# Kernel tuning notes

Hardware: AMD Instinct MI355X
Metric: run time of the kernel (lower is better)

## Reference

```python
"""One inference step of a hybrid decoder layer stack (Hymba-style parallel head groups).

Each layer: RMSNorm -> single combined input projection whose columns are partitioned
between two parallel head groups reading the same normalised input:
  A) Griffin RG-LRU recurrent group (12 heads x 128): gelu gate branch * RG-LRU(conv4(x_a))
  B) short gated convolution group (8 channel groups x 128): B * conv3(C * v)
Each group output gets a per-head RMSNorm; the outputs are concatenated and sent through
ONE output projection, added to the residual. Then RMSNorm -> gated MLP whose gate branch
passes a causal depthwise width-3 convolution before GeLU (ConvFFN), residual add.
A final RMSNorm closes the trunk. 16 learned meta tokens are prepended to prompt sequences.

Inputs:
  x_prompt        (BATCH, SEQ, D_MODEL)
  x_sample        (DEC_BATCH, DEC_SEQ, D_MODEL)
  state_lru_h     (DEPTH, DEC_BATCH, D_A)              RG-LRU hidden state
  state_lru_conv  (DEPTH, DEC_BATCH, CONV_A-1, D_A)    last 3 pre-conv rows of RG-LRU branch
  state_sconv     (DEPTH, DEC_BATCH, CONV_B-1, D_B)    last 2 rows of C*v (short-conv input)
  state_ffn_conv  (DEPTH, DEC_BATCH, CONV_F-1, D_FF)   last 2 up-projected gate rows of ConvFFN
  meta_tokens     (N_META, D_MODEL)
  per-layer weights stacked on a leading DEPTH axis, g_final (D_MODEL,)

Output tuple:
  y_prompt            (BATCH, SEQ, D_MODEL)
  y_sample            (DEC_BATCH, DEC_SEQ, D_MODEL)
  new_p_lru_h         (DEPTH, BATCH, D_A)
  new_p_lru_conv      (DEPTH, BATCH, CONV_A-1, D_A)
  new_p_sconv         (DEPTH, BATCH, CONV_B-1, D_B)
  new_p_ffn_conv      (DEPTH, BATCH, CONV_F-1, D_FF)
  new_s_lru_h         (DEPTH, DEC_BATCH, D_A)
  new_s_lru_conv      (DEPTH, DEC_BATCH, CONV_A-1, D_A)
  new_s_sconv         (DEPTH, DEC_BATCH, CONV_B-1, D_B)
  new_s_ffn_conv      (DEPTH, DEC_BATCH, CONV_F-1, D_FF)
"""
import jax, jax.numpy as jnp
from jax import lax

D_MODEL = 2048
BATCH = 4
SEQ = 2048
DEPTH = 1
DEC_BATCH = 128
DEC_SEQ = 8

N_META = 16
D_A = 1536
LRU_BLOCK = 128
N_LRU_BLOCKS = D_A // LRU_BLOCK
CONV_A = 4
LRU_C = 8.0
D_B = 1024
N_SC_GROUPS = 8
CONV_B = 3
D_MIX = D_A + D_B
D_IN = 2 * D_A + 3 * D_B
D_FF = 3 * D_MODEL
CONV_F = 3
EPS = 1e-6


def rmsnorm(x, g):
    xf = x.astype(jnp.float32)
    ms = jnp.mean(xf * xf, axis=-1, keepdims=True)
    return (xf * lax.rsqrt(ms + EPS) * g.astype(jnp.float32)).astype(x.dtype)


def group_rmsnorm(y, g, n_groups):
    shp = y.shape
    yf = y.astype(jnp.float32).reshape(shp[:-1] + (n_groups, shp[-1] // n_groups))
    ms = jnp.mean(yf * yf, axis=-1, keepdims=True)
    yn = (yf * lax.rsqrt(ms + EPS)).reshape(shp)
    return (yn * g.astype(jnp.float32)).astype(y.dtype)


def causal_dwconv(x, buf, w):
    width = w.shape[0]
    t_len = x.shape[1]
    xp = jnp.concatenate([buf.astype(x.dtype), x], axis=1)
    w = w.astype(x.dtype)
    y = xp[:, 0:t_len] * w[0]
    for k in range(1, width):
        y = y + xp[:, k:k + t_len] * w[k]
    return y, xp[:, t_len:]


def rg_lru(x, h0, w_gate_a, b_gate_a, w_gate_x, b_gate_x, lam):
    bsz, t_len, _ = x.shape
    xf = x.astype(jnp.float32)
    xb = xf.reshape(bsz, t_len, N_LRU_BLOCKS, LRU_BLOCK)
    r = jax.nn.sigmoid(jnp.einsum("btnk,nkj->btnj", xb, w_gate_a.astype(jnp.float32)).reshape(bsz, t_len, D_A)
                       + b_gate_a.astype(jnp.float32))
    i = jax.nn.sigmoid(jnp.einsum("btnk,nkj->btnj", xb, w_gate_x.astype(jnp.float32)).reshape(bsz, t_len, D_A)
                       + b_gate_x.astype(jnp.float32))
    log_a = -LRU_C * r * jax.nn.softplus(-lam.astype(jnp.float32))
    a = jnp.exp(log_a)
    u = jnp.sqrt(-jnp.expm1(2.0 * log_a)) * (i * xf)

    def step(h, au):
        a_t, u_t = au
        h = a_t * h + u_t
        return h, h

    h_last, hs = lax.scan(step, h0.astype(jnp.float32),
                          (jnp.swapaxes(a, 0, 1), jnp.swapaxes(u, 0, 1)))
    return jnp.swapaxes(hs, 0, 1), h_last


def hybrid_layer(x, st_h, st_rconv, st_sconv, st_fconv,
                 g_mix, w_in, conv_a_w, conv_a_b, w_gate_a, b_gate_a, w_gate_x, b_gate_x,
                 lru_lambda, conv_b_w, g_out_a, g_out_b, w_o, g_ffn, w_up, conv_f_w,
                 conv_f_b, w_down):
    xn = rmsnorm(x, g_mix)
    z = jnp.einsum("btd,de->bte", xn, w_in)
    xa, ga, gb, gc, vb = jnp.split(z, [D_A, 2 * D_A, 2 * D_A + D_B, 2 * D_A + 2 * D_B], axis=-1)
    xa_c, new_rconv = causal_dwconv(xa, st_rconv, conv_a_w)
    xa_c = xa_c + conv_a_b
    hs, new_h = rg_lru(xa_c, st_h, w_gate_a, b_gate_a, w_gate_x, b_gate_x, lru_lambda)
    y_a = jax.nn.gelu(ga) * hs.astype(x.dtype)
    u = gc * vb
    uc, new_sconv = causal_dwconv(u, st_sconv, conv_b_w)
    y_b = gb * uc
    y_mix = jnp.concatenate([group_rmsnorm(y_a, g_out_a, N_LRU_BLOCKS),
                             group_rmsnorm(y_b, g_out_b, N_SC_GROUPS)], axis=-1)
    x = x + jnp.einsum("bte,ed->btd", y_mix, w_o)
    xn2 = rmsnorm(x, g_ffn)
    up = jnp.einsum("btd,df->btf", xn2, w_up)
    gate, val = jnp.split(up, [D_FF], axis=-1)
    gate_c, new_fconv = causal_dwconv(gate, st_fconv, conv_f_w)
    hid = jax.nn.gelu(gate_c + conv_f_b) * val
    x = x + jnp.einsum("btf,fd->btd", hid, w_down)
    return x, new_h, new_rconv, new_sconv, new_fconv


def setup_inputs(seed: int = 0) -> dict:
    key = jax.random.key(seed)
    ks = jax.random.split(key, 32)
    f32 = jnp.float32
    L = DEPTH

    def nrm(k, shape, scale):
        return jax.random.normal(k, shape, f32) * scale

    a0 = jax.random.uniform(ks[15], (L, D_A), f32, 0.9, 0.999)
    return {
        "x_prompt": nrm(ks[0], (BATCH, SEQ, D_MODEL), 1.0),
        "x_sample": nrm(ks[1], (DEC_BATCH, DEC_SEQ, D_MODEL), 1.0),
        "state_lru_h": nrm(ks[2], (L, DEC_BATCH, D_A), 0.5),
        "state_lru_conv": nrm(ks[3], (L, DEC_BATCH, CONV_A - 1, D_A), 1.0),
        "state_sconv": nrm(ks[4], (L, DEC_BATCH, CONV_B - 1, D_B), 1.0),
        "state_ffn_conv": nrm(ks[5], (L, DEC_BATCH, CONV_F - 1, D_FF), 1.0),
        "meta_tokens": nrm(ks[6], (N_META, D_MODEL), 1.0),
        "g_mix": 1.0 + nrm(ks[7], (L, D_MODEL), 0.02),
        "w_in": nrm(ks[8], (L, D_MODEL, D_IN), D_MODEL ** -0.5),
        "conv_a_w": nrm(ks[9], (L, CONV_A, D_A), CONV_A ** -0.5),
        "conv_a_b": nrm(ks[10], (L, D_A), 0.02),
        "w_gate_a": nrm(ks[11], (L, N_LRU_BLOCKS, LRU_BLOCK, LRU_BLOCK), LRU_BLOCK ** -0.5),
        "b_gate_a": nrm(ks[12], (L, D_A), 0.02),
        "w_gate_x": nrm(ks[13], (L, N_LRU_BLOCKS, LRU_BLOCK, LRU_BLOCK), LRU_BLOCK ** -0.5),
        "b_gate_x": nrm(ks[14], (L, D_A), 0.02),
        "lru_lambda": jnp.log(a0) - jnp.log1p(-a0),
        "conv_b_w": nrm(ks[16], (L, CONV_B, D_B), CONV_B ** -0.5),
        "g_out_a": 1.0 + nrm(ks[17], (L, D_A), 0.02),
        "g_out_b": 1.0 + nrm(ks[18], (L, D_B), 0.02),
        "w_o": nrm(ks[19], (L, D_MIX, D_MODEL), D_MIX ** -0.5),
        "g_ffn": 1.0 + nrm(ks[20], (L, D_MODEL), 0.02),
        "w_up": nrm(ks[21], (L, D_MODEL, 2 * D_FF), D_MODEL ** -0.5),
        "conv_f_w": nrm(ks[22], (L, CONV_F, D_FF), CONV_F ** -0.5),
        "conv_f_b": nrm(ks[23], (L, D_FF), 0.02),
        "w_down": nrm(ks[24], (L, D_FF, D_MODEL), D_FF ** -0.5),
        "g_final": 1.0 + nrm(ks[25], (D_MODEL,), 0.02),
    }


def reference(x_prompt, x_sample, state_lru_h, state_lru_conv, state_sconv, state_ffn_conv,
              meta_tokens, g_mix, w_in, conv_a_w, conv_a_b, w_gate_a, b_gate_a, w_gate_x,
              b_gate_x, lru_lambda, conv_b_w, g_out_a, g_out_b, w_o, g_ffn, w_up, conv_f_w,
              conv_f_b, w_down, g_final):
    dt = x_prompt.dtype
    meta = jnp.broadcast_to(meta_tokens.astype(dt)[None], (BATCH, N_META, D_MODEL))
    xp = jnp.concatenate([meta, x_prompt], axis=1)
    xs = x_sample
    zero_h = jnp.zeros((BATCH, D_A), jnp.float32)
    zero_rconv = jnp.zeros((BATCH, CONV_A - 1, D_A), dt)
    zero_sconv = jnp.zeros((BATCH, CONV_B - 1, D_B), dt)
    zero_fconv = jnp.zeros((BATCH, CONV_F - 1, D_FF), dt)

    p_h, p_rc, p_sc, p_fc = [], [], [], []
    s_h, s_rc, s_sc, s_fc = [], [], [], []
    for l in range(DEPTH):
        lw = (g_mix[l], w_in[l], conv_a_w[l], conv_a_b[l], w_gate_a[l], b_gate_a[l],
              w_gate_x[l], b_gate_x[l], lru_lambda[l], conv_b_w[l], g_out_a[l], g_out_b[l],
              w_o[l], g_ffn[l], w_up[l], conv_f_w[l], conv_f_b[l], w_down[l])
        xp, h1, rc1, sc1, fc1 = hybrid_layer(xp, zero_h, zero_rconv, zero_sconv, zero_fconv, *lw)
        xs, h2, rc2, sc2, fc2 = hybrid_layer(xs, state_lru_h[l], state_lru_conv[l],
                                             state_sconv[l], state_ffn_conv[l], *lw)
        p_h.append(h1); p_rc.append(rc1); p_sc.append(sc1); p_fc.append(fc1)
        s_h.append(h2); s_rc.append(rc2); s_sc.append(sc2); s_fc.append(fc2)

    y_prompt = rmsnorm(xp, g_final)[:, N_META:]
    y_sample = rmsnorm(xs, g_final)
    return (y_prompt, y_sample,
            jnp.stack(p_h), jnp.stack(p_rc), jnp.stack(p_sc), jnp.stack(p_fc),
            jnp.stack(s_h), jnp.stack(s_rc), jnp.stack(s_sc), jnp.stack(s_fc))
```

## Files before the change

### kernel.hip

```cpp
#include <hip/hip_runtime.h>
#include <cstdio>

#ifndef REP_MASK
#define REP_MASK 0x00
#endif
#ifndef MK_N_LAUNCHES
#define MK_N_LAUNCHES 1
#endif

#define LAS __attribute__((address_space(3)))
#define CAS __attribute__((address_space(4)))
typedef unsigned short bf16_t;
typedef short bf16x8 __attribute__((ext_vector_type(8)));
typedef float f32x4 __attribute__((ext_vector_type(4)));
typedef unsigned u32x4 __attribute__((ext_vector_type(4)));
typedef unsigned u32x2 __attribute__((ext_vector_type(2)));

constexpr int D = 2048, NMETA = 16, SEQ = 2048, TP = SEQ + NMETA, NB = 4, MPR = NB * TP;
constexpr int NS = 128, TS = 8, MSR = NS * TS, M = MPR + MSR;
constexpr int MP = 9472;
constexpr int DA = 1536, DB = 1024, DIN = 6144, DMIX = 2560, DFF = 6144, NH = 12;
constexpr float EPS = 1e-6f;
constexpr int NCH = 33;
constexpr size_t O_YP = 0, O_YS = O_YP + (size_t)NB * SEQ * D, O_PH = O_YS + (size_t)MSR * D, O_PRC = O_PH + NB * DA,
                 O_PSC = O_PRC + NB * 3 * DA, O_PFC = O_PSC + NB * 2 * DB, O_SH = O_PFC + NB * 2 * DFF, O_SRC = O_SH + NS * DA,
                 O_SSC = O_SRC + (size_t)NS * 3 * DA, O_SFC = O_SSC + (size_t)NS * 2 * DB, O_END = O_SFC + (size_t)NS * 2 * DFF;
constexpr size_t MiB = 1u << 20;
constexpr int CW_TK6 = 4096, CTL_WORDS = 4096 + 128 * 64;
constexpr int P6_SPLIT = 4, P4_SPLIT = 4, CW_TK4 = CW_TK6 + 64 * 64;
constexpr int GRID = 256;
constexpr size_t WS_WIN = 1 * MiB;
constexpr size_t WS_WO = WS_WIN + (size_t)DIN * D * 2;
constexpr size_t WS_WUP = WS_WO + (size_t)D * DMIX * 2;
constexpr size_t WS_WDN = WS_WUP + (size_t)2 * DFF * D * 2;
constexpr size_t WS_WG = WS_WDN + (size_t)D * DFF * 2;
constexpr size_t WS_XB = WS_WG + (size_t)2 * NH * 128 * 128 * 2;
constexpr size_t XB_ROWS = 9600;
constexpr size_t WS_Z = WS_XB + XB_ROWS * D * 2;
constexpr size_t WS_YM = WS_Z + (size_t)MP * DIN * 2;
constexpr size_t WS_RS1 = WS_YM + (size_t)MP * DMIX * 2;
constexpr size_t WS_SSQ = WS_RS1 + (size_t)MP * 4;
constexpr size_t WS_TOT = WS_SSQ + (size_t)MP * 32 * 4;
constexpr size_t WS_END = WS_TOT + (size_t)NB * NCH * DA * 2 * 4;

struct Params;
typedef const CAS Params& PRef;
struct Params {
    const float *x_prompt, *x_sample, *st_h, *st_rc, *st_sc, *st_fc, *meta, *g_mix, *w_in, *conv_a_w, *conv_a_b, *w_gate_a, *b_gate_a,
        *w_gate_x, *b_gate_x, *lam, *conv_b_w, *g_out_a, *g_out_b, *w_o, *g_ffn, *w_up, *conv_f_w, *conv_f_b, *w_down, *g_final;
    float* out; unsigned char* ws; int ph_lo, ph_hi;
};

__device__ __forceinline__ unsigned cvt_pk_bf16(float lo, float hi) { unsigned r; asm volatile("v_cvt_pk_bf16_f32 %0, %1, %2" : "=v"(r) : "v"(lo), "v"(hi)); return r; }
__device__ __forceinline__ float bf_lo(unsigned w) { return __builtin_bit_cast(float, w << 16); }
__device__ __forceinline__ float bf_hi(unsigned w) { return __builtin_bit_cast(float, w & 0xffff0000u); }
__device__ __forceinline__ void unpack8(const u32x4 w, float (&f)[8]) { f[0] = bf_lo(w.x); f[1] = bf_hi(w.x); f[2] = bf_lo(w.y); f[3] = bf_hi(w.y); f[4] = bf_lo(w.z); f[5] = bf_hi(w.z); f[6] = bf_lo(w.w); f[7] = bf_hi(w.w); }
__device__ __forceinline__ u32x4 pack8(const float (&f)[8]) { u32x4 w; w.x = cvt_pk_bf16(f[0], f[1]); w.y = cvt_pk_bf16(f[2], f[3]); w.z = cvt_pk_bf16(f[4], f[5]); w.w = cvt_pk_bf16(f[6], f[7]); return w; }
__device__ __forceinline__ float wave_sum(float v) {
#pragma unroll
    for (int o = 1; o < 64; o <<= 1) v += __shfl_xor(v, o);
    return v;
}
__device__ __forceinline__ float sum16(float v) {
    v += __shfl_xor(v, 1); v += __shfl_xor(v, 2); v += __shfl_xor(v, 4); v += __shfl_xor(v, 8); return v;
}
__device__ __forceinline__ float sigmoidf_(float x) { return __builtin_amdgcn_rcpf(1.0f + __expf(-x)); }
__device__ __forceinline__ float gelu_tanh(float x) {
    const float t = x * (1.0f + 0.044715f * x * x) * (-2.0f * 0.7978845608028654f * 1.4426950408889634f);
    return x * __builtin_amdgcn_rcpf(1.0f + __builtin_amdgcn_exp2f(t));
}
__device__ __forceinline__ int opaque_tid() { int t = threadIdx.x; asm volatile("" : "+v"(t)); return t; }
template <int CTRL> __device__ __forceinline__ float dppf(float old, float src) {
    return __builtin_bit_cast(float, __builtin_amdgcn_update_dpp(__builtin_bit_cast(int, old), __builtin_bit_cast(int, src), CTRL, 0xF, 0xF, false));
}
__device__ __forceinline__ void row_decode(int r, int& is_s, int& seq, int& t) {
    if (r < MPR) { seq = (r >= TP) + (r >= 2 * TP) + (r >= 3 * TP); t = r - seq * TP; is_s = 0; }
    else { const int q = r - MPR; seq = q >> 3; t = q & 7; is_s = 1; }
}
__device__ __forceinline__ const float* x_row_ptr(const float* xp, const float* xs, const float* meta, int r) {
    int is_s, seq, t; row_decode(r, is_s, seq, t);
    if (is_s) return xs + (size_t)(r - MPR) * D;
    return t < NMETA ? meta + (size_t)t * D : xp + ((size_t)seq * SEQ + (t - NMETA)) * D;
}
__device__ __forceinline__ float* y_row_ptr(float* out, int r) {
    if (r >= M) return nullptr;
    int is_s, seq, t; row_decode(r, is_s, seq, t);
    if (is_s) return out + O_YS + (size_t)(r - MPR) * D;
    return t < NMETA ? nullptr : out + O_YP + ((size_t)seq * SEQ + (t - NMETA)) * D;
}

namespace pg8 {
constexpr int BM = 256, BK = 64, HALF = 128, HTB = HALF * BK * 2, STAGE_BYTES = 8 * HTB, NXCD = 8, WGM = 2;
__host__ __device__ __forceinline__ int lds_byte(int r, int c) { const int st = (r >> 4) * 2 + (c >> 5), rr = r & 15, cc = c & 31, ob = rr * 64 + cc * 2; return st * 1024 + (ob ^ (((ob >> 9) & 1) << 5)); }
__host__ __device__ __forceinline__ void stage_rc(int b, int& R, int& C) { const int st = b / 1024, sb = b % 1024, swz = sb ^ (((sb >> 9) & 1) << 5); R = (st >> 1) * 16 + swz / 64; C = (st & 1) * 32 + (swz % 64) / 2; }
struct Unit { int pm, pn, kb, nk, piece, lu, idx; };
struct Gemm { const bf16_t* A; const bf16_t* Bt; int nM, nN, K; size_t a_tstep, a_hstep; };
struct StaticOrder {
    int nM, nN, nwg, G, c, nt, split, nfull, nleft, limit = 1 << 20, first = 0;
    __device__ __forceinline__ void init(int nM_, int nN_, int G_, int c_, int nt_, int split_) { nM = nM_; nN = nN_; nwg = nM * nN; G = G_; c = c_; nt = nt_; nfull = (nwg / G) * G; nleft = nwg - nfull;
        split = (split_ > 1 && nleft > 0 && nleft * split_ <= G && (nt / split_) * split_ == nt && ((nt / split_) & 1) == 0) ? split_ : 1; }
    __device__ __forceinline__ void map(int L, Unit& u) const {
        int wgid = L; { const int q = nwg / NXCD, r = nwg % NXCD, xcd = wgid % NXCD, off = wgid / NXCD; wgid = (xcd < r ? xcd * (q + 1) : r * (q + 1) + (xcd - r) * q) + off; }
        const int nig = WGM * nN, gid = wgid / nig, rem = wgid - gid * nig, fm = gid * WGM, glast = nM % WGM;
        if (nM - fm >= WGM || glast == 0) { u.pm = fm + (rem & (WGM - 1)); u.pn = rem / WGM; }
        else { u.pm = fm + rem % glast; u.pn = rem / glast; }
    }
    __device__ __forceinline__ bool next(int i, Unit& u) const {
        u.kb = 0; u.nk = nt; u.piece = -1; u.lu = 0; u.idx = i;
        i += first; if (i >= limit) return false;
        const long L = (long)i * G + c;
        if (L < nfull || split == 1) { if (L >= nwg) return false; map((int)L, u); return true; }
// ... 121 lines not shown
    PG8_WAIT_V(0);
    if constexpr (!ALIGN_EPI) { if (wr == 0) PG8_BAR; }
    PG8_BAR;
    if constexpr (Epi::SPLIT) {
    if (cur.piece >= 0 && !dry) {
        float* slab0 = slabs + (size_t)cur.lu * (8 * 4 * 8192);
        {
            const __amdgpu_buffer_rsrc_t rs = __builtin_amdgcn_make_buffer_rsrc((void*)slab0, (short)0, 8 * 4 * 32768, 0x00020000);
#pragma unroll
            for (int a = 0; a < 2; ++a)
#pragma unroll
                for (int m = 0; m < 4; ++m) {
                    const int gq = a * 4 + m;
                    if ((gq >> 1) != cur.piece) {
#pragma unroll
                        for (int b = 0; b < 2; ++b)
#pragma unroll
                            for (int n = 0; n < 2; ++n) __builtin_amdgcn_raw_buffer_store_b128(__builtin_bit_cast(u32x4, acc[a][b][m][n]), rs, (gq * 4 + cur.piece) * 32768 + (b * 2 + n) * 8192 + tid * 16, 0, 16);
                    }
                }
        }
        asm volatile("s_waitcnt vmcnt(0)" ::: "memory");
        __syncthreads();
        if (tid == 0) {
            __hip_atomic_fetch_add(tickets + 64 * cur.lu, 1u, __ATOMIC_RELAXED, __HIP_MEMORY_SCOPE_AGENT);
            unsigned sp = 0;
            while (__hip_atomic_load(tickets + 64 * cur.lu, __ATOMIC_RELAXED, __HIP_MEMORY_SCOPE_AGENT) < 4u) { __builtin_amdgcn_s_sleep(2); if (++sp > (1u << 20)) break; }
            __builtin_amdgcn_fence(__ATOMIC_ACQUIRE, "agent"); asm volatile("s_waitcnt vmcnt(0)" ::: "memory");
        }
        __syncthreads();
        switch (cur.piece) {
            case 0: reduce_rowgroup<0, 0, 0>(acc, slab0, tid); reduce_rowgroup<0, 0, 1>(acc, slab0, tid); break;
            case 1: reduce_rowgroup<1, 0, 2>(acc, slab0, tid); reduce_rowgroup<1, 0, 3>(acc, slab0, tid); break;
            case 2: reduce_rowgroup<2, 1, 0>(acc, slab0, tid); reduce_rowgroup<2, 1, 1>(acc, slab0, tid); break;
            default: reduce_rowgroup<3, 1, 2>(acc, slab0, tid); reduce_rowgroup<3, 1, 3>(acc, slab0, tid); break;
        }
        E(acc, cur, wr, wc, fr, fq, 3u << (2 * cur.piece));
    }
    }
#undef PG8_SA
#undef PG8_SB
#undef PG8_STAGE
#undef PG8_LDA
#undef PG8_LDB
#undef PG8_MMA
#undef PG8_WAIT_V
#undef PG8_WAIT_L
#undef PG8_BAR
#undef PG8_SCHED
}
}

typedef f32x4 Acc[2][2][4][2];

struct EpiZ {
    static constexpr bool SPLIT = false;
    const float* rstd1; bf16_t* z; float* out;
    __device__ __forceinline__ void operator()(const Acc& acc, const pg8::Unit& u, int wr, int wc, int fr, int fq) const {
        asm volatile("" : "+v"(fr), "+v"(fq));
        const int col0 = u.pn * 256 + wc * 32 + 8 * fq;
#pragma unroll
        for (int ai = 0; ai < 2; ++ai)
#pragma unroll
            for (int m = 0; m < 4; ++m) {
                const int r = u.pm * 256 + ai * 128 + wr * 64 + m * 16 + fr;
                if (r < M) {
                    const float rs = rstd1[r];
                    int is_s, seq, t; row_decode(r, is_s, seq, t);
                    float* so = nullptr;
                    if (u.pn < 6) { if (is_s) { if (t >= TS - 3) so = out + O_SRC + ((size_t)seq * 3 + (t - (TS - 3))) * DA; } else { if (t >= TP - 3) so = out + O_PRC + ((size_t)seq * 3 + (t - (TP - 3))) * DA; } }
#pragma unroll
                    for (int bj = 0; bj < 2; ++bj) {
                        const f32x4 v0 = acc[ai][bj][m][0] * rs, v1 = acc[ai][bj][m][1] * rs;
                        u32x4 w; w.x = cvt_pk_bf16(v0[0], v0[1]); w.y = cvt_pk_bf16(v0[2], v0[3]); w.z = cvt_pk_bf16(v1[0], v1[1]); w.w = cvt_pk_bf16(v1[2], v1[3]);
                        *(u32x4*)(z + (size_t)r * DIN + col0 + bj * 128) = w;
                        if (so) { *(f32x4*)(so + col0 + bj * 128) = v0; *(f32x4*)(so + col0 + bj * 128 + 4) = v1; }
                    }
                }
            }
    }
};
struct EpiX1 {
    static constexpr bool SPLIT = true;
    const float *xp, *xs, *meta; float* out; bf16_t* x1b; float* ssq;
    __device__ __forceinline__ void operator()(const Acc& acc, const pg8::Unit& u, int wr, int wc, int fr, int fq, unsigned gmask = 0xffu) const {
        asm volatile("" : "+v"(fr), "+v"(fq));
        const int col0 = u.pn * 256 + wc * 32 + 8 * fq;
#pragma unroll
        for (int ai = 0; ai < 2; ++ai) {
            if (!((gmask >> (ai * 4)) & 0xfu)) continue;
            f32x4 xv[4][2][2];
#pragma unroll
            for (int m = 0; m < 4; ++m) {
                const int r = u.pm * 256 + ai * 128 + wr * 64 + m * 16 + fr;
                const float* xr = x_row_ptr(xp, xs, meta, r < M ? r : 0) + col0;
#pragma unroll
                for (int bj = 0; bj < 2; ++bj) { xv[m][bj][0] = *(const f32x4*)(xr + bj * 128); xv[m][bj][1] = *(const f32x4*)(xr + bj * 128 + 4); }
            }
#pragma unroll
            for (int m = 0; m < 4; ++m) {
                if (!((gmask >> (ai * 4 + m)) & 1u)) continue;
                const int r = u.pm * 256 + ai * 128 + wr * 64 + m * 16 + fr;
                const bool valid = r < M;
                float* yd = y_row_ptr(out, r);
                float ss = 0.f;
#pragma unroll
                for (int bj = 0; bj < 2; ++bj) {
                    const int c = col0 + bj * 128;
                    const f32x4 v0 = acc[ai][bj][m][0] + xv[m][bj][0], v1 = acc[ai][bj][m][1] + xv[m][bj][1];
                    ss += (v0[0] * v0[0] + v0[1] * v0[1]) + (v0[2] * v0[2] + v0[3] * v0[3]) + (v1[0] * v1[0] + v1[1] * v1[1]) + (v1[2] * v1[2] + v1[3] * v1[3]);
                    if (yd) { *(f32x4*)(yd + c) = v0; *(f32x4*)(yd + c + 4) = v1; }
                    if (valid) { u32x4 w; w.x = cvt_pk_bf16(v0[0], v0[1]); w.y = cvt_pk_bf16(v0[2], v0[3]); w.z = cvt_pk_bf16(v1[0], v1[1]); w.w = cvt_pk_bf16(v1[2], v1[3]);
                        *(u32x4*)(x1b + (size_t)r * D + c) = w; }
                }
                ss += __shfl_xor(ss, 16); ss += __shfl_xor(ss, 32);
                if (valid && fq == 0) ssq[(size_t)r * 32 + u.pn * 4 + wc] = ss;
            }
        }
    }
};
struct EpiOut {
    static constexpr bool SPLIT = true;
    float* out;
    __device__ __forceinline__ void operator()(const Acc& acc, const pg8::Unit& u, int wr, int wc, int fr, int fq, unsigned gmask = 0xffu) const {
        asm volatile("" : "+v"(fr), "+v"(fq));
        const int col0 = u.pn * 256 + wc * 32 + 8 * fq;
#pragma unroll
        for (int ai = 0; ai < 2; ++ai) {
            if (!((gmask >> (ai * 4)) & 0xfu)) continue;
            f32x4 xv[4][2][2];
#pragma unroll
            for (int m = 0; m < 4; ++m) {
                const int r = u.pm * 256 + ai * 128 + wr * 64 + m * 16 + fr;
                const float* yd = y_row_ptr(out, r); const float* ys = (yd ? yd : out) + col0;
#pragma unroll
                for (int bj = 0; bj < 2; ++bj) { xv[m][bj][0] = *(const f32x4*)(ys + bj * 128); xv[m][bj][1] = *(const f32x4*)(ys + bj * 128 + 4); }
            }
#pragma unroll
            for (int m = 0; m < 4; ++m) {
                if (!((gmask >> (ai * 4 + m)) & 1u)) continue;
                const int r = u.pm * 256 + ai * 128 + wr * 64 + m * 16 + fr;
                float* yd = y_row_ptr(out, r);
                if (yd) {
#pragma unroll
                    for (int bj = 0; bj < 2; ++bj) {
                        const int c = col0 + bj * 128;
                        *(f32x4*)(yd + c) = acc[ai][bj][m][0] + xv[m][bj][0]; *(f32x4*)(yd + c + 4) = acc[ai][bj][m][1] + xv[m][bj][1];
                    }
                }
            }
        }
    }
};
struct EpiFFN {
    static constexpr bool SPLIT = false;
    const float *cw, *cb, *st_fc; bf16_t* hid; float* out; const LAS float* rstab;
    __device__ __forceinline__ void operator()(Acc& acc, const pg8::Unit& u, int wr, int wc, int fr, int fq) const {
        asm volatile("" : "+v"(fr), "+v"(fq));
        const int gbase = 252 * u.pm - 2 + 126 * wr;
        const int f0 = 128 * u.pn + 32 * wc + 8 * fq;
        const f32x4 w0a = *(const f32x4*)(cw + f0), w0b = *(const f32x4*)(cw + f0 + 4);
        const f32x4 w1a = *(const f32x4*)(cw + DFF + f0), w1b = *(const f32x4*)(cw + DFF + f0 + 4);
        const f32x4 w2a = *(const f32x4*)(cw + 2 * DFF + f0), w2b = *(const f32x4*)(cw + 2 * DFF + f0 + 4);
        const f32x4 bba = *(const f32x4*)(cb + f0), bbb = *(const f32x4*)(cb + f0 + 4);
        const LAS float* rt = rstab + u.idx * 256 + wr * 128 + fr;
#pragma unroll
        for (int ai = 0; ai < 2; ++ai)
#pragma unroll
            for (int m = 0; m < 4; ++m) {
                const float rs = rt[64 * ai + 16 * m];
#pragma unroll
                for (int bj = 0; bj < 2; ++bj)
#pragma unroll
                    for (int n = 0; n < 2; ++n) acc[ai][bj][m][n] *= rs;
            }
        const bool has_samples = 252 * u.pm + 252 > MPR;
#pragma unroll
        for (int ai = 0; ai < 2; ++ai)
#pragma unroll
            for (int m = 0; m < 4; ++m) {
                const int j = 64 * ai + 16 * m + fr, r = gbase + j;
                const bool valid = (j >= 2) && (r < M);
                const f32x4 c0 = acc[ai][0][m][0], c1 = acc[ai][0][m][1];
                const int pai = (m == 0) ? (ai == 0 ? 0 : ai - 1) : ai, pm_ = (m == 0) ? (ai == 0 ? 0 : 3) : m - 1;
                const f32x4 q0 = acc[pai][0][pm_][0], q1 = acc[pai][0][pm_][1];
                f32x4 p1a, p1b, p2a, p2b;
#pragma unroll
                for (int e = 0; e < 4; ++e) {
                    p1a[e] = dppf<0x111>(dppf<0x121>(0.f, q0[e]), c0[e]); p1b[e] = dppf<0x111>(dppf<0x121>(0.f, q1[e]), c1[e]);
                    p2a[e] = dppf<0x112>(dppf<0x122>(0.f, q0[e]), c0[e]); p2b[e] = dppf<0x112>(dppf<0x122>(0.f, q1[e]), c1[e]);
                }
                int is_s, seq, t; row_decode(valid ? r : 0, is_s, seq, t);
                if (!has_samples) {
                    const f32x4 zz = (f32x4){0.f, 0.f, 0.f, 0.f};
                    if (t == 0) { p1a = zz; p1b = zz; }
                    if (t < 2) { p2a = zz; p2b = zz; }
                } else if (valid && t < 2) {
                    f32x4 s0a = (f32x4){0.f, 0.f, 0.f, 0.f}, s0b = s0a, s1a = s0a, s1b = s0a;
                    if (is_s) { const float* sp = st_fc + (size_t)seq * 2 * DFF + f0; s0a = *(const f32x4*)sp; s0b = *(const f32x4*)(sp + 4); s1a = *(const f32x4*)(sp + DFF); s1b = *(const f32x4*)(sp + DFF + 4); }
                    if (t == 0) { p1a = s1a; p1b = s1b; p2a = s0a; p2b = s0b; } else { p2a = s1a; p2b = s1b; }
                }
                const f32x4 ga = w0a * p2a + w1a * p1a + w2a * c0 + bba, gb = w0b * p2b + w1b * p1b + w2b * c1 + bbb;
                const f32x4 va = acc[ai][1][m][0], vb = acc[ai][1][m][1];
                if (valid) {
                    u32x4 w;
                    w.x = cvt_pk_bf16(gelu_tanh(ga[0]) * va[0], gelu_tanh(ga[1]) * va[1]); w.y = cvt_pk_bf16(gelu_tanh(ga[2]) * va[2], gelu_tanh(ga[3]) * va[3]);
                    w.z = cvt_pk_bf16(gelu_tanh(gb[0]) * vb[0], gelu_tanh(gb[1]) * vb[1]); w.w = cvt_pk_bf16(gelu_tanh(gb[2]) * vb[2], gelu_tanh(gb[3]) * vb[3]);
                    *(u32x4*)(hid + (size_t)r * DFF + f0) = w;
                    const int T = is_s ? TS : TP;
                    if (t >= T - 2) { float* so = out + (is_s ? O_SFC : O_PFC) + ((size_t)seq * 2 + (t - (T - 2))) * DFF + f0; *(f32x4*)so = c0; *(f32x4*)(so + 4) = c1; }
                }
                if (m & 1) __builtin_amdgcn_sched_barrier(0);
            }
    }
};
__device__ __forceinline__ void ffn_rstd_table(const float* ssq, LAS float* tab, const pg8::StaticOrder& S) {
    const int tid = opaque_tid(), q = tid >> 1, half = tid & 1;
    pg8::Unit u;
    for (int i = 0; S.next(i, u); ++i) {
        int r = 252 * u.pm - 2 + 126 * (q >> 7) + (q & 127); r = r < 0 ? 0 : (r >= M ? M - 1 : r);
        const float* sp = ssq + (size_t)r * 32 + 16 * half;
        const f32x4 a = *(const f32x4*)sp, b = *(const f32x4*)(sp + 4), c = *(const f32x4*)(sp + 8), d = *(const f32x4*)(sp + 12);
        float sm = (((a[0] + a[1]) + (a[2] + a[3])) + ((b[0] + b[1]) + (b[2] + b[3]))) + (((c[0] + c[1]) + (c[2] + c[3])) + ((d[0] + d[1]) + (d[2] + d[3])));
        sm += __shfl_xor(sm, 1);
        if (half == 0) tab[i * 256 + q] = __builtin_amdgcn_rsqf(sm * (1.0f / D) + EPS);
    }
}

struct EpiProbe {
    static constexpr bool SPLIT = false;
// ... 295 lines not shown
            for (int e = 0; e < 8; ++e) {
                const int nb = 2 * ks + (e >> 2), rg = e & 3;
                const float rr = __builtin_amdgcn_rcpf(1.0f + __builtin_amdgcn_exp2f(__builtin_fmaf(aa[nb][rg], -1.4426950408889634f, e < 4 ? bga0[rg] : bga1[rg])));
                const float ii = __builtin_amdgcn_rcpf(1.0f + __builtin_amdgcn_exp2f(__builtin_fmaf(ax[nb][rg], -1.4426950408889634f, e < 4 ? bgx0[rg] : bgx1[rg])));
                const float a = __builtin_amdgcn_exp2f(rr * (e < 4 ? sp0[rg] : sp1[rg]));
                const float om = __builtin_fmaf(-a, a, 1.0f);
                Pv[e] = a; Sv[e] = __builtin_amdgcn_sqrtf(om > 0.f ? om : 0.f) * (ii * xc[ks][e]);
            }
            if constexpr (IS_S) {
#pragma unroll
                for (int e = 0; e < 8; ++e) { scan8(Pv[e], Sv[e], t8); hv[e] = __builtin_fmaf(Pv[e], e < 4 ? h0a[e & 3] : h0b[e & 3], Sv[e]); }
            } else {
#pragma unroll
                for (int e = 0; e < 8; e += 2) scan16x2(Pv[e], Sv[e], Pv[e + 1], Sv[e + 1]);
#pragma unroll
                for (int e = 0; e < 8; ++e) {
                    hv[e] = __builtin_fmaf(Pv[e], hin[ks][e], Sv[e]);
                    hin[ks][e] = bcast15(hv[e], lane);
                    if constexpr (PASS == 1) Pt[ks][e] *= bcast15(Pv[e], lane);
                }
            }
            if constexpr (PASS == 2) {
#pragma unroll
                for (int e = 0; e < 8; ++e) { y[ks][e] = gelu_tanh(gav[e]) * hv[e]; ss += y[ks][e] * y[ks][e]; }
            }
            if constexpr (PASS == 2) {
                if (IS_S ? (t8 == 7) : (seg == LRU_NSEG - 1 && fr == 15)) {
                    float* ho = p.out + (IS_S ? O_SH + (size_t)sq * DA : O_PH + (size_t)b * DA) + gch + 32 * ks;
                    *(f32x4*)ho = (f32x4){hv[0], hv[1], hv[2], hv[3]}; *(f32x4*)(ho + 4) = (f32x4){hv[4], hv[5], hv[6], hv[7]};
                }
            }
        }
        if constexpr (PASS == 2) {
            ss += __shfl_xor(ss, 16); ss += __shfl_xor(ss, 32);
            const float rn = __builtin_amdgcn_rsqf(ss * (1.0f / 128.0f) + EPS);
#pragma unroll
            for (int ks = 0; ks < 4; ++ks) {
                const f32x4 g0 = *(const LAS f32x4*)(CT + 8 * 128 + 32 * ks), g1 = *(const LAS f32x4*)(CT + 8 * 128 + 32 * ks + 4);
                float o[8];
#pragma unroll
                for (int e = 0; e < 8; ++e) o[e] = y[ks][e] * rn * (e < 4 ? g0[e & 3] : g1[e & 3]);
                *(u32x4*)(ym + (size_t)r * DMIX + gch + 32 * ks) = pack8(o);
            }
        }
    }
    if constexpr (PASS == 1 && !IS_S) {
        if (fr == 0) {
            float* tp = tot + ((size_t)(b * LRU_NSEG + seg) * 2) * DA + gch;
#pragma unroll
            for (int ks = 0; ks < 4; ++ks) {
                *(f32x4*)(tp + 32 * ks) = (f32x4){Pt[ks][0], Pt[ks][1], Pt[ks][2], Pt[ks][3]}; *(f32x4*)(tp + 32 * ks + 4) = (f32x4){Pt[ks][4], Pt[ks][5], Pt[ks][6], Pt[ks][7]};
                *(f32x4*)(tp + DA + 32 * ks) = (f32x4){hin[ks][0], hin[ks][1], hin[ks][2], hin[ks][3]}; *(f32x4*)(tp + DA + 32 * ks + 4) = (f32x4){hin[ks][4], hin[ks][5], hin[ks][6], hin[ks][7]};
            }
        }
    }
}
template <int PASS>
__device__ __forceinline__ void mixer_phase(PRef p, LAS unsigned char* lds, int G) {
    const int tid = opaque_tid(), wave = __builtin_amdgcn_readfirstlane(tid >> 6);
    for (int v = blockIdx.x; v < NH * LRU_WG_PER_HEAD; v += G) {
        const int n = v / LRU_WG_PER_HEAD;
        __syncthreads();
        if (!(PASS == 2 && G == GRID && p.ph_lo <= 2))
        {
            const bf16_t* wg = (const bf16_t*)(p.ws + WS_WG);
            for (int i = tid; i < 2 * 128 * 16; i += 512) { const int g = i >> 11, row = (i >> 4) & 127, c16 = i & 15;
                *(LAS u32x4*)(lds + g * L_WX + row * LW_STRIDE + c16 * 16) = *(const u32x4*)(wg + (((size_t)g * NH + n) * 128 + row) * 128 + c16 * 8); }
            LAS float* CTw = (LAS float*)(lds + L_CT);
            for (int i = tid; i < 9 * 128; i += 512) { const int k = i >> 7, c = i & 127, ch = n * 128 + c;
                float vv;
                if (k < 4) vv = p.conv_a_w[k * DA + ch]; else if (k == 4) vv = p.conv_a_b[ch]; else if (k == 5) vv = -1.4426950408889634f * p.b_gate_a[ch]; else if (k == 6) vv = -1.4426950408889634f * p.b_gate_x[ch];
                else if (k == 7) vv = -8.0f * 1.4426950408889634f * log1pf(__expf(-p.lam[ch])); else vv = p.g_out_a[ch];
                CTw[i] = vv; }
        }
        __syncthreads();
        const int wi = (v % LRU_WG_PER_HEAD) * 8 + wave;
        if (wi < LRU_PITEMS) lru_wave_item<PASS, false>(p, lds, n, wi / LRU_NSEG, wi % LRU_NSEG);
        else if (PASS == 2 && wi < LRU_PITEMS + LRU_SITEMS) lru_wave_item<PASS, true>(p, lds, n, wi - LRU_PITEMS, 0);
    }
    if (G == 256 && (int)blockIdx.x >= MIX_IDLE_WG0) convert_items(p, lds, ((int)blockIdx.x - MIX_IDLE_WG0) * 8 + wave, (G - MIX_IDLE_WG0) * 8, PASS == 1 ? IT_S1 : IT_S2, PASS == 1 ? IT_S2 : IT_S3);
    if (PASS == 1) { branch_b(p, G); if ((REP_MASK >> 11) & 1) branch_b(p, G); }
}

__device__ __forceinline__ void final_phase(PRef p, int G, float* probe_dst = nullptr) {
    const int tid_ = opaque_tid(), lane = tid_ & 63, gw = blockIdx.x * 8 + (tid_ >> 6), NGW = G * 8;
    f32x4 gf[8];
#pragma unroll
    for (int j = 0; j < 8; ++j) gf[j] = ((const f32x4*)p.g_final)[lane + 64 * j];
    for (int r = gw; r < NB * SEQ + MSR; r += NGW) {
        f32x4* yr = (f32x4*)(p.out + (size_t)r * D) + lane;
        f32x4 v[8]; float s = 0.f;
#pragma unroll
        for (int j = 0; j < 8; ++j) { v[j] = yr[64 * j]; s += (v[j][0] * v[j][0] + v[j][1] * v[j][1]) + (v[j][2] * v[j][2] + v[j][3] * v[j][3]); }
        s = wave_sum(s);
        const float rs = __builtin_amdgcn_rsqf(s * (1.0f / D) + EPS);
        f32x4* yo = probe_dst ? (f32x4*)(probe_dst + (size_t)r * D) + lane : yr;
#pragma unroll
        for (int j = 0; j < 8; ++j) yo[64 * j] = v[j] * rs * gf[j];
    }
}


#define XB_TMO      128
#define XB_XCNT(j)  (256  + 64 * (j))
#define XB_XSUB(j)  (1280 + 64 * (j))
#define XB_XGEN(j)  (2304 + 64 * (j))
#define XB_TOP      3328
#define XB_TOPGEN   3392
#define XCD_BAR_WORDS 3456
#define XB_SPIN_CAP (1u << 18)
__device__ __forceinline__ unsigned xb_ld(unsigned* p)              { return __hip_atomic_load(p, __ATOMIC_RELAXED, __HIP_MEMORY_SCOPE_AGENT); }
__device__ __forceinline__ unsigned xb_add(unsigned* p, unsigned v) { return __hip_atomic_fetch_add(p, v, __ATOMIC_RELAXED, __HIP_MEMORY_SCOPE_AGENT); }
__device__ __forceinline__ unsigned xb_xcc_id() { return (unsigned)__builtin_amdgcn_s_getreg((3 << 11) | 20) & 0xFu; }
#define XB_SPIN(cond, bar) do { unsigned _sp = 0; while (cond) { __builtin_amdgcn_s_sleep(1); \
    if ((++_sp & 255u) == 0u) { if (xb_ld(&(bar)[XB_TMO])) break; if (_sp > XB_SPIN_CAP) { atomicAdd(&(bar)[XB_TMO], 1u); break; } } } } while (0)
struct XcdBarrier { unsigned* bar; unsigned x; volatile LAS unsigned* st; };
__device__ __forceinline__ XcdBarrier xcd_barrier_post(unsigned* bar, volatile LAS unsigned* st) {
    XcdBarrier b; b.bar = bar; b.x = xb_xcc_id(); b.st = st;
    if (threadIdx.x == 0) (void)xb_add(&bar[XB_XCNT(b.x)], 1u);
    return b;
}
__device__ __forceinline__ void xcd_barrier_complete(unsigned* bar, unsigned x, unsigned& nloc, unsigned& nx) {
    const unsigned G = gridDim.x * gridDim.y * gridDim.z;
    unsigned sum, cnt, mine, sp = 0u;
    for (;;) {
        sum = 0u; cnt = 0u; mine = 0u;
#pragma unroll
        for (unsigned j = 0; j < 16; ++j) { const unsigned c = xb_ld(&bar[XB_XCNT(j)]); sum += c; cnt += (c > 0u) ? 1u : 0u; mine = (j == x) ? c : mine; }
        if (sum == G) break;
        __builtin_amdgcn_s_sleep(1);
        if ((++sp & 255u) == 0u) { if (xb_ld(&bar[XB_TMO])) break; if (sp > XB_SPIN_CAP) { atomicAdd(&bar[XB_TMO], 1u); break; } }
    }
    nloc = mine > 0u ? mine : 1u; nx = cnt > 0u ? cnt : 1u;
}
__device__ __forceinline__ void xcd_barrier(const XcdBarrier& b) {
    asm volatile("s_waitcnt vmcnt(0)" ::: "memory");
    __syncthreads();
    if (threadIdx.x == 0) {
        unsigned* bar = b.bar;
        __builtin_amdgcn_s_waitcnt(0);
        unsigned nloc = b.st[0], nx = b.st[1];
        if (nloc == 0u) { xcd_barrier_complete(bar, b.x, nloc, nx); b.st[0] = nloc; b.st[1] = nx; }
        const unsigned old = xb_add(&bar[XB_XSUB(b.x)], 1u);
        const unsigned gen = old / nloc;
        if (old + 1u == (gen + 1u) * nloc) {
            __builtin_amdgcn_fence(__ATOMIC_RELEASE, "agent");
            asm volatile("s_waitcnt vmcnt(0)" ::: "memory");
            const unsigned og = xb_add(&bar[XB_TOP], 1u);
            const unsigned tg = og / nx;
            if (og + 1u == (tg + 1u) * nx) xb_add(&bar[XB_TOPGEN], 1u);
            else XB_SPIN(xb_ld(&bar[XB_TOPGEN]) == tg, bar);
            __builtin_amdgcn_fence(__ATOMIC_ACQUIRE, "agent");
            xb_add(&bar[XB_XGEN(b.x)], 1u);
            asm volatile("s_waitcnt vmcnt(0)" ::: "memory");
        } else {
            XB_SPIN(xb_ld(&bar[XB_XGEN(b.x)]) == gen, bar);
            __builtin_amdgcn_fence(__ATOMIC_ACQUIRE, "agent");
            asm volatile("s_waitcnt vmcnt(0)" ::: "memory");
        }
    }
    __syncthreads();
}

constexpr int LDS_BYTES = 131072 + 1024 + 8 * 1024;
constexpr int N_PHASES = 8;
__global__ void __launch_bounds__(512, 2) hymba_fwd(Params p) {
    extern __shared__ __attribute__((aligned(16))) unsigned char lds_raw[];
    LAS unsigned char* lds = (LAS unsigned char*)lds_raw;
    constexpr int G = GRID;
    if ((int)gridDim.x != GRID) return;
    const CAS Params* kp = (const CAS Params*)__builtin_amdgcn_kernarg_segment_ptr();
#define P_HERE (*({ const CAS Params* q_ = kp; asm volatile("" : "+s"(q_)); q_; }))
    unsigned char* ws = p.ws;
    volatile LAS unsigned* misc = (volatile LAS unsigned*)(lds + 131072);
    if (threadIdx.x < 8) misc[threadIdx.x] = 0u;
    __syncthreads();
    XcdBarrier bar = xcd_barrier_post((unsigned*)ws, misc);
    const int lo = p.ph_lo, hi = p.ph_hi;
#ifndef PH_MASK
#define PH_MASK 0xff
#endif
#define IN(k) (((PH_MASK >> (k)) & 1) && lo <= (k) && (k) < hi)
#define SEAM(k) do { if (IN(k) && IN((k) + 1)) xcd_barrier(bar); } while (0)
#define REPEAT(k) for (int rep_ = 0; rep_ < ((((REP_MASK) >> (k)) & 1) ? 2 : 1); ++rep_, (rep_ < ((((REP_MASK) >> (k)) & 1) ? 2 : 1) ? xcd_barrier(bar) : (void)0))
    if (IN(0)) REPEAT(0) phase0(P_HERE, lds, G);
    SEAM(0);
    if (IN(1)) REPEAT(1) {
        pg8::Gemm g{(const bf16_t*)(ws + WS_XB) + (size_t)16 * D, (const bf16_t*)(ws + WS_WIN), MP / 256, DIN / 256, D, (size_t)256 * D * 2, (size_t)128 * D * 2};
        pg8::StaticOrder S; S.init(g.nM, g.nN, G, (int)blockIdx.x, D / 64, 1);
        PRef q = P_HERE; EpiZ E{(const float*)(ws + WS_RS1), (bf16_t*)(ws + WS_Z), q.out};
        pg8::gemm_phase<EpiZ, false, true, true>(lds, g, S, E, nullptr, nullptr);
        if ((int)blockIdx.x >= P1_TAIL_WG0 && G == 256) convert_items(P_HERE, lds, ((int)blockIdx.x - P1_TAIL_WG0) * 8 + (opaque_tid() >> 6), (G - P1_TAIL_WG0) * 8, IT_O, IT_S1);
        else if (G != 256) convert_items(P_HERE, lds, (int)blockIdx.x * 8 + (opaque_tid() >> 6), G * 8, IT_O, IT_S3);
    }
    SEAM(1);
    if (IN(2)) REPEAT(2) mixer_phase<1>(P_HERE, lds, G);
    SEAM(2);
    if (IN(3)) REPEAT(3) mixer_phase<2>(P_HERE, lds, G);
    SEAM(3);
    if (IN(4)) REPEAT(4) {
        pg8::Gemm g{(const bf16_t*)(ws + WS_YM), (const bf16_t*)(ws + WS_WO), MP / 256, D / 256, DMIX, (size_t)256 * DMIX * 2, (size_t)128 * DMIX * 2};
        pg8::StaticOrder S; S.init(g.nM, g.nN, G, (int)blockIdx.x, DMIX / 64, P4_SPLIT);
        PRef q = P_HERE; EpiX1 E{q.x_prompt, q.x_sample, q.meta, q.out, (bf16_t*)(ws + WS_XB) + (size_t)16 * D, (float*)(ws + WS_SSQ)};
        pg8::gemm_phase<EpiX1, false, true, true>(lds, g, S, E, (float*)(ws + WS_Z), (unsigned*)ws + CW_TK4);
        if ((int)blockIdx.x >= P4_TAIL_WG0 && G == 256) convert_items(P_HERE, lds, ((int)blockIdx.x - P4_TAIL_WG0) * 8 + (opaque_tid() >> 6), (G - P4_TAIL_WG0) * 8, IT_S3, IT_G);
        else if (G != 256) convert_items(P_HERE, lds, (int)blockIdx.x * 8 + (opaque_tid() >> 6), G * 8, IT_S3, IT_G);
    }
    SEAM(4);
    if (IN(5)) REPEAT(5) {
        pg8::Gemm g{(const bf16_t*)(ws + WS_XB) + (size_t)14 * D, (const bf16_t*)(ws + WS_WUP), 37, 2 * DFF / 256, D, (size_t)252 * D * 2, (size_t)64 * D * 2};
        pg8::StaticOrder S; S.init(g.nM, g.nN, G, (int)blockIdx.x, D / 64, 1);
        LAS float* rstab = (LAS float*)(lds + 131072 + 1024);
        ffn_rstd_table((const float*)(ws + WS_SSQ), rstab, S); __syncthreads();
        PRef q = P_HERE; EpiFFN E{q.conv_f_w, q.conv_f_b, q.st_fc, (bf16_t*)(ws + WS_Z), q.out, rstab};
        if ((REP_MASK >> 10) & 1) { EpiProbe Ep{(bf16_t*)(ws + WS_Z)}; pg8::gemm_phase<EpiProbe, true, true, true>(lds, g, S, Ep, nullptr, nullptr); xcd_barrier(bar); }
        pg8::gemm_phase<EpiFFN, true, true, true>(lds, g, S, E, nullptr, nullptr);
    }
    SEAM(5);
    if (IN(6)) {
        pg8::Gemm g{(const bf16_t*)(ws + WS_Z), (const bf16_t*)(ws + WS_WDN), MP / 256, D / 256, DFF, (size_t)256 * DFF * 2, (size_t)128 * DFF * 2};
        pg8::StaticOrder S; S.init(g.nM, g.nN, G, (int)blockIdx.x, DFF / 64, P6_SPLIT);
        PRef q = P_HERE; EpiOut E{q.out};
        if ((REP_MASK >> 6) & 1) { pg8::gemm_phase<EpiOut, false, true, true>(lds, g, S, E, (float*)(ws + WS_WIN), (unsigned*)ws + CW_TK6, true); xcd_barrier(bar); }
        if ((REP_MASK >> 9) & 1) { pg8::StaticOrder S3; S3.init(g.nM, g.nN, G, (int)blockIdx.x, DFF / 64, P6_SPLIT); S3.first = 1; EpiOut E3{(float*)(ws + WS_END)};
            pg8::gemm_phase<EpiOut, false, true, true>(lds, g, S3, E3, (float*)(ws + WS_WIN), (unsigned*)ws + CW_TK6 + 64 * 64); xcd_barrier(bar); }
        if ((REP_MASK >> 8) & 1) { pg8::StaticOrder S2; S2.init(g.nM, g.nN, G, (int)blockIdx.x, DFF / 64, 1); S2.limit = 1; EpiOut E2{(float*)(ws + WS_END)};
            pg8::gemm_phase<EpiOut, false, true, true>(lds, g, S2, E2, nullptr, nullptr); xcd_barrier(bar); }
        pg8::gemm_phase<EpiOut, false, true, true>(lds, g, S, E, (float*)(ws + WS_WIN), (unsigned*)ws + CW_TK6);
    }
    SEAM(6);
    if (IN(7)) { if ((REP_MASK >> 7) & 1) { final_phase(P_HERE, G, (float*)(ws + WS_Z)); xcd_barrier(bar); }
        final_phase(P_HERE, G); }
#undef IN
#undef SEAM
}

extern "C" void kernel_launch(void* const* d_in, const int* in_sizes, int n_in, void* d_out, int out_size, void* d_ws, size_t ws_size, hipStream_t stream) {
    static int grid = 0;
    if (grid == 0) {
        if (n_in != 26 || (size_t)out_size != O_END || ws_size < WS_END) { fprintf(stderr, "kernel_launch: unexpected problem (n_in %d, out %d, ws %zu; need ws >= %zu)\n", n_in, out_size, ws_size, (size_t)WS_END); grid = -1; return; }
        int dev = 0, cus = 0, per_cu = 0;
        hipGetDevice(&dev); hipDeviceGetAttribute(&cus, hipDeviceAttributeMultiprocessorCount, dev);
        if (hipFuncSetAttribute((const void*)hymba_fwd, hipFuncAttributeMaxDynamicSharedMemorySize, LDS_BYTES) != hipSuccess) { fprintf(stderr, "kernel_launch: hipFuncSetAttribute failed\n"); grid = -1; return; }
        if (hipOccupancyMaxActiveBlocksPerMultiprocessor(&per_cu, (const void*)hymba_fwd, 512, LDS_BYTES) != hipSuccess || per_cu < 1) { fprintf(stderr, "kernel_launch: occupancy query says %d\n", per_cu); grid = -1; return; }
        if (cus < GRID) { fprintf(stderr, "kernel_launch: built for a %d-CU device, found %d CUs\n", GRID, cus); grid = -1; return; }
        grid = GRID;
    }
    if (grid < 0) return;
    Params p{};
    const float** f = (const float**)&p;
    for (int i = 0; i < 26; ++i) f[i] = (const float*)d_in[i];
    p.out = (float*)d_out; p.ws = (unsigned char*)d_ws;
    if (hipMemsetAsync(d_ws, 0, CTL_WORDS * 4, stream) != hipSuccess) { fprintf(stderr, "kernel_launch: memset failed\n"); return; }
    if (MK_N_LAUNCHES == 1) {
        p.ph_lo = 0; p.ph_hi = N_PHASES;
        hipLaunchKernelGGL(hymba_fwd, dim3(grid), dim3(512), LDS_BYTES, stream, p);
    } else {
        for (int k = 0; k < N_PHASES; ++k) { p.ph_lo = k; p.ph_hi = k + 1; hipLaunchKernelGGL(hymba_fwd, dim3(grid), dim3(512), LDS_BYTES, stream, p); }
    }
}
```

Measured before the change: 1.116 ms.

## Keep residual stream in bf16 workspace instead of fp32 output buffer

```diff
diff --git a/kernel.hip b/kernel.hip
--- a/kernel.hip
+++ b/kernel.hip
@@ -26,7 +26,7 @@
                  O_PSC = O_PRC + NB * 3 * DA, O_PFC = O_PSC + NB * 2 * DB, O_SH = O_PFC + NB * 2 * DFF, O_SRC = O_SH + NS * DA,
                  O_SSC = O_SRC + (size_t)NS * 3 * DA, O_SFC = O_SSC + (size_t)NS * 2 * DB, O_END = O_SFC + (size_t)NS * 2 * DFF;
 constexpr size_t MiB = 1u << 20;
-constexpr int CW_TK6 = 4096, CTL_WORDS = 4096 + 128 * 64;
+constexpr int CW_TK6 = 4096, CTL_WORDS = 4096 + 256 * 64;
 constexpr int P6_SPLIT = 4, P4_SPLIT = 4, CW_TK4 = CW_TK6 + 64 * 64;
 constexpr int GRID = 256;
 constexpr size_t WS_WIN = 1 * MiB;
@@ -314,7 +314,7 @@
 };
 struct EpiX1 {
     static constexpr bool SPLIT = true;
-    const float *xp, *xs, *meta; float* out; bf16_t* x1b; float* ssq;
+    const float *xp, *xs, *meta; bf16_t* x1b; float* ssq;
     __device__ __forceinline__ void operator()(const Acc& acc, const pg8::Unit& u, int wr, int wc, int fr, int fq, unsigned gmask = 0xffu) const {
         asm volatile("" : "+v"(fr), "+v"(fq));
         const int col0 = u.pn * 256 + wc * 32 + 8 * fq;
@@ -334,14 +334,12 @@
                 if (!((gmask >> (ai * 4 + m)) & 1u)) continue;
                 const int r = u.pm * 256 + ai * 128 + wr * 64 + m * 16 + fr;
                 const bool valid = r < M;
-                float* yd = y_row_ptr(out, r);
                 float ss = 0.f;
 #pragma unroll
                 for (int bj = 0; bj < 2; ++bj) {
                     const int c = col0 + bj * 128;
                     const f32x4 v0 = acc[ai][bj][m][0] + xv[m][bj][0], v1 = acc[ai][bj][m][1] + xv[m][bj][1];
                     ss += (v0[0] * v0[0] + v0[1] * v0[1]) + (v0[2] * v0[2] + v0[3] * v0[3]) + (v1[0] * v1[0] + v1[1] * v1[1]) + (v1[2] * v1[2] + v1[3] * v1[3]);
-                    if (yd) { *(f32x4*)(yd + c) = v0; *(f32x4*)(yd + c + 4) = v1; }
                     if (valid) { u32x4 w; w.x = cvt_pk_bf16(v0[0], v0[1]); w.y = cvt_pk_bf16(v0[2], v0[3]); w.z = cvt_pk_bf16(v1[0], v1[1]); w.w = cvt_pk_bf16(v1[2], v1[3]);
                         *(u32x4*)(x1b + (size_t)r * D + c) = w; }
                 }
@@ -353,31 +351,32 @@
 };
 struct EpiOut {
     static constexpr bool SPLIT = true;
-    float* out;
+    const bf16_t* x1b; bf16_t* x2b;
     __device__ __forceinline__ void operator()(const Acc& acc, const pg8::Unit& u, int wr, int wc, int fr, int fq, unsigned gmask = 0xffu) const {
         asm volatile("" : "+v"(fr), "+v"(fq));
         const int col0 = u.pn * 256 + wc * 32 + 8 * fq;
 #pragma unroll
         for (int ai = 0; ai < 2; ++ai) {
             if (!((gmask >> (ai * 4)) & 0xfu)) continue;
-            f32x4 xv[4][2][2];
+            u32x4 xv[4][2];
 #pragma unroll
             for (int m = 0; m < 4; ++m) {
                 const int r = u.pm * 256 + ai * 128 + wr * 64 + m * 16 + fr;
-                const float* yd = y_row_ptr(out, r); const float* ys = (yd ? yd : out) + col0;
-#pragma unroll
-                for (int bj = 0; bj < 2; ++bj) { xv[m][bj][0] = *(const f32x4*)(ys + bj * 128); xv[m][bj][1] = *(const f32x4*)(ys + bj * 128 + 4); }
+                const bf16_t* xr = x1b + (size_t)(r < M ? r : 0) * D + col0;
+#pragma unroll
+                for (int bj = 0; bj < 2; ++bj) xv[m][bj] = *(const u32x4*)(xr + bj * 128);
             }
 #pragma unroll
             for (int m = 0; m < 4; ++m) {
                 if (!((gmask >> (ai * 4 + m)) & 1u)) continue;
                 const int r = u.pm * 256 + ai * 128 + wr * 64 + m * 16 + fr;
-                float* yd = y_row_ptr(out, r);
-                if (yd) {
+                if (r < M) {
 #pragma unroll
                     for (int bj = 0; bj < 2; ++bj) {
-                        const int c = col0 + bj * 128;
-                        *(f32x4*)(yd + c) = acc[ai][bj][m][0] + xv[m][bj][0]; *(f32x4*)(yd + c + 4) = acc[ai][bj][m][1] + xv[m][bj][1];
+                        float xf[8]; unpack8(xv[m][bj], xf);
+                        const f32x4 a0 = acc[ai][bj][m][0], a1 = acc[ai][bj][m][1];
+                        u32x4 w; w.x = cvt_pk_bf16(a0[0] + xf[0], a0[1] + xf[1]); w.y = cvt_pk_bf16(a0[2] + xf[2], a0[3] + xf[3]); w.z = cvt_pk_bf16(a1[0] + xf[4], a1[1] + xf[5]); w.w = cvt_pk_bf16(a1[2] + xf[6], a1[3] + xf[7]);
+                        *(u32x4*)(x2b + (size_t)r * D + col0 + bj * 128) = w;
                     }
                 }
             }
@@ -839,24 +838,26 @@
     if (PASS == 1) { branch_b(p, G); if ((REP_MASK >> 11) & 1) branch_b(p, G); }
 }
 
-__device__ __forceinline__ void final_phase(PRef p, int G, float* probe_dst = nullptr) {
+__device__ __forceinline__ void final_phase(PRef p, int G) {
     const int tid_ = opaque_tid(), lane = tid_ & 63, gw = blockIdx.x * 8 + (tid_ >> 6), NGW = G * 8;
+    const bf16_t* x2b = (const bf16_t*)(p.ws + WS_YM);
     f32x4 gf[8];
 #pragma unroll
     for (int j = 0; j < 8; ++j) gf[j] = ((const f32x4*)p.g_final)[lane + 64 * j];
-    for (int r = gw; r < NB * SEQ + MSR; r += NGW) {
-        f32x4* yr = (f32x4*)(p.out + (size_t)r * D) + lane;
+    for (int o = gw; o < NB * SEQ + MSR; o += NGW) {
+        const int r = o < NB * SEQ ? (o / SEQ) * TP + NMETA + (o % SEQ) : MPR + (o - NB * SEQ);
+        const u32x2* xr = (const u32x2*)(x2b + (size_t)r * D) + lane;
         f32x4 v[8]; float s = 0.f;
 #pragma unroll
-        for (int j = 0; j < 8; ++j) { v[j] = yr[64 * j]; s += (v[j][0] * v[j][0] + v[j][1] * v[j][1]) + (v[j][2] * v[j][2] + v[j][3] * v[j][3]); }
+        for (int j = 0; j < 8; ++j) { const u32x2 w = xr[64 * j]; v[j] = (f32x4){bf_lo(w.x), bf_hi(w.x), bf_lo(w.y), bf_hi(w.y)};
+            s += (v[j][0] * v[j][0] + v[j][1] * v[j][1]) + (v[j][2] * v[j][2] + v[j][3] * v[j][3]); }
         s = wave_sum(s);
         const float rs = __builtin_amdgcn_rsqf(s * (1.0f / D) + EPS);
-        f32x4* yo = probe_dst ? (f32x4*)(probe_dst + (size_t)r * D) + lane : yr;
+        f32x4* yo = (f32x4*)(p.out + (size_t)o * D) + lane;
 #pragma unroll
         for (int j = 0; j < 8; ++j) yo[64 * j] = v[j] * rs * gf[j];
     }
 }
-
 
 #define XB_TMO      128
 #define XB_XCNT(j)  (256  + 64 * (j))
@@ -958,8 +959,8 @@
     if (IN(4)) REPEAT(4) {
         pg8::Gemm g{(const bf16_t*)(ws + WS_YM), (const bf16_t*)(ws + WS_WO), MP / 256, D / 256, DMIX, (size_t)256 * DMIX * 2, (size_t)128 * DMIX * 2};
         pg8::StaticOrder S; S.init(g.nM, g.nN, G, (int)blockIdx.x, DMIX / 64, P4_SPLIT);
-        PRef q = P_HERE; EpiX1 E{q.x_prompt, q.x_sample, q.meta, q.out, (bf16_t*)(ws + WS_XB) + (size_t)16 * D, (float*)(ws + WS_SSQ)};
-        pg8::gemm_phase<EpiX1, false, true, true>(lds, g, S, E, (float*)(ws + WS_Z), (unsigned*)ws + CW_TK4);
+        PRef q = P_HERE; EpiX1 E{q.x_prompt, q.x_sample, q.meta, (bf16_t*)(ws + WS_XB) + (size_t)16 * D, (float*)(ws + WS_SSQ)};
+        pg8::gemm_phase<EpiX1, false, true, true>(lds, g, S, E, (float*)(ws + WS_Z), (unsigned*)ws + CW_TK4 + rep_ * 128 * 64);
         if ((int)blockIdx.x >= P4_TAIL_WG0 && G == 256) convert_items(P_HERE, lds, ((int)blockIdx.x - P4_TAIL_WG0) * 8 + (opaque_tid() >> 6), (G - P4_TAIL_WG0) * 8, IT_S3, IT_G);
         else if (G != 256) convert_items(P_HERE, lds, (int)blockIdx.x * 8 + (opaque_tid() >> 6), G * 8, IT_S3, IT_G);
     }
@@ -977,17 +978,11 @@
     if (IN(6)) {
         pg8::Gemm g{(const bf16_t*)(ws + WS_Z), (const bf16_t*)(ws + WS_WDN), MP / 256, D / 256, DFF, (size_t)256 * DFF * 2, (size_t)128 * DFF * 2};
         pg8::StaticOrder S; S.init(g.nM, g.nN, G, (int)blockIdx.x, DFF / 64, P6_SPLIT);
-        PRef q = P_HERE; EpiOut E{q.out};
-        if ((REP_MASK >> 6) & 1) { pg8::gemm_phase<EpiOut, false, true, true>(lds, g, S, E, (float*)(ws + WS_WIN), (unsigned*)ws + CW_TK6, true); xcd_barrier(bar); }
-        if ((REP_MASK >> 9) & 1) { pg8::StaticOrder S3; S3.init(g.nM, g.nN, G, (int)blockIdx.x, DFF / 64, P6_SPLIT); S3.first = 1; EpiOut E3{(float*)(ws + WS_END)};
-            pg8::gemm_phase<EpiOut, false, true, true>(lds, g, S3, E3, (float*)(ws + WS_WIN), (unsigned*)ws + CW_TK6 + 64 * 64); xcd_barrier(bar); }
-        if ((REP_MASK >> 8) & 1) { pg8::StaticOrder S2; S2.init(g.nM, g.nN, G, (int)blockIdx.x, DFF / 64, 1); S2.limit = 1; EpiOut E2{(float*)(ws + WS_END)};
-            pg8::gemm_phase<EpiOut, false, true, true>(lds, g, S2, E2, nullptr, nullptr); xcd_barrier(bar); }
+        EpiOut E{(const bf16_t*)(ws + WS_XB) + (size_t)16 * D, (bf16_t*)(ws + WS_YM)};
         pg8::gemm_phase<EpiOut, false, true, true>(lds, g, S, E, (float*)(ws + WS_WIN), (unsigned*)ws + CW_TK6);
     }
     SEAM(6);
-    if (IN(7)) { if ((REP_MASK >> 7) & 1) { final_phase(P_HERE, G, (float*)(ws + WS_Z)); xcd_barrier(bar); }
-        final_phase(P_HERE, G); }
+    if (IN(7)) REPEAT(7) final_phase(P_HERE, G);
 #undef IN
 #undef SEAM
 }
```

Result: faster. 1.074 ms (-3.8%).
